# Kernel tuning notes

Hardware: AMD Instinct MI355X
Metric: run time of the kernel (lower is better)

Reference implementation:

```python
"""Hybrid streaming-encoder trunk (YOCO-style dual path): gMLP spatial-gating layers (mixer A) followed by
forgetting-attention layers (mixer B) that all read ONE shared K/V computed from the stream after the last A layer.
Every layer runs its token-mixer heads and 4 memory cross-attention heads in parallel from one combined input
projection, merged by concatenation into one output projection, then a causal depthwise-conv gated FFN.

Inputs:  x (BATCH, SEQ, D_MODEL), mem (BATCH, 256, D_MODEL), plus parameters.
Output:  (BATCH, SEQ, D_MODEL).
"""
import jax, jax.numpy as jnp
from jax import lax

D_MODEL = 1024
BATCH = 8
SEQ = 2048
DEPTH = 2

N_MEM = 256
HEAD_DIM = 64
MIX_WIDTH = D_MODEL
N_MEM_HEADS = 4
MEM_WIDTH = N_MEM_HEADS * HEAD_DIM
TOK_WIDTH = MIX_WIDTH - MEM_WIDTH
N_FOX_HEADS = TOK_WIDTH // HEAD_DIM
GMLP_BLOCK = 128
GMLP_GROUPS = 4
GMLP_GROUP_WIDTH = TOK_WIDTH // GMLP_GROUPS
D_FF = 2816
CONV_WIDTH = 3
Q_BLOCK = 128
N_A = DEPTH // 2
N_B = DEPTH - N_A
EPS = 1e-6


def rmsnorm(x, g):
    xf = x.astype(jnp.float32)
    y = xf * lax.rsqrt(jnp.mean(xf * xf, axis=-1, keepdims=True) + EPS)
    return (y * g.astype(jnp.float32)).astype(x.dtype)


def memory_attention(q_mem, mem, mem_norm, w_mem_kv):
    b, s = q_mem.shape[:2]
    kv = rmsnorm(mem, mem_norm) @ w_mem_kv
    k = kv[..., :MEM_WIDTH].reshape(b, N_MEM, N_MEM_HEADS, HEAD_DIM)
    v = kv[..., MEM_WIDTH:].reshape(b, N_MEM, N_MEM_HEADS, HEAD_DIM)
    q = q_mem.reshape(b, s, N_MEM_HEADS, HEAD_DIM)
    logits = jnp.einsum("bqhd,bkhd->bhqk", q, k).astype(jnp.float32) * (HEAD_DIM ** -0.5)
    p = jax.nn.softmax(logits, axis=-1).astype(v.dtype)
    o = jnp.einsum("bhqk,bkhd->bqhd", p, v)
    return o.reshape(b, s, MEM_WIDTH)


def gmlp_spatial_gating(u, v, v_norm, w_s, b_s):
    b, s, _ = v.shape
    n = s // GMLP_BLOCK
    vn = rmsnorm(v, v_norm).reshape(b, n, GMLP_BLOCK, GMLP_GROUPS, GMLP_GROUP_WIDTH)
    causal = jnp.tril(jnp.ones((GMLP_BLOCK, GMLP_BLOCK), dtype=bool))
    w = jnp.where(causal[None], w_s, jnp.zeros_like(w_s))
    mixed = jnp.einsum("gts,bnsgc->bntgc", w, vn) + b_s.T[None, None, :, :, None]
    return u * mixed.reshape(b, s, TOK_WIDTH)


def forgetting_attention(q, k, v, log_f_cum):
    s = q.shape[1]
    scale = HEAD_DIM ** -0.5
    c = jnp.transpose(log_f_cum, (0, 2, 1))
    outs = []
    for i in range(s // Q_BLOCK):
        q0, q1 = i * Q_BLOCK, (i + 1) * Q_BLOCK
        logits = jnp.einsum("bqhd,bkhd->bhqk", q[:, q0:q1], k[:, :q1]).astype(jnp.float32) * scale
        decay = c[:, :, q0:q1, None] - c[:, :, None, :q1]
        qpos = jnp.arange(q0, q1)[:, None]
        kpos = jnp.arange(q1)[None, :]
        logits = jnp.where(qpos >= kpos, logits + decay, -jnp.inf)
        p = jax.nn.softmax(logits, axis=-1).astype(v.dtype)
        outs.append(jnp.einsum("bhqk,bkhd->bqhd", p, v[:, :q1]))
    return jnp.concatenate(outs, axis=1)


def conv_ffn(x, w_in, conv_w, conv_b, w_out):
    s = x.shape[1]
    h = x @ w_in
    hp = jnp.pad(h, ((0, 0), (CONV_WIDTH - 1, 0), (0, 0)))
    hc = conv_b + conv_w[CONV_WIDTH - 1] * h
    for j in range(CONV_WIDTH - 1):
        hc = hc + conv_w[j] * hp[:, j:j + s]
    gate, up = hc[..., :D_FF], hc[..., D_FF:]
    return (jax.nn.silu(gate) * up) @ w_out


def setup_inputs(seed: int = 0) -> dict:
    key = jax.random.key(seed)
    ks = iter(jax.random.split(key, 64))

    def nrm(shape, scale):
        return jax.random.normal(next(ks), shape, jnp.float32) * scale

    def gain(shape):
        return 1.0 + nrm(shape, 0.05)

    D = D_MODEL
    inv = D ** -0.5
    inp = {}
    inp["x"] = nrm((BATCH, SEQ, D), 1.0)
    inp["mem"] = nrm((BATCH, N_MEM, D), 1.0)
    inp["a_norm1"] = gain((N_A, D))
    inp["a_w_in"] = nrm((N_A, D, 2 * TOK_WIDTH + MEM_WIDTH), inv)
    inp["a_v_norm"] = gain((N_A, TOK_WIDTH))
    inp["a_w_s"] = nrm((N_A, GMLP_GROUPS, GMLP_BLOCK, GMLP_BLOCK), 0.5 * GMLP_BLOCK ** -0.5)
    inp["a_b_s"] = 1.0 + nrm((N_A, GMLP_GROUPS, GMLP_BLOCK), 0.1)
    inp["a_mem_norm"] = gain((N_A, D))
    inp["a_w_mem_kv"] = nrm((N_A, D, 2 * MEM_WIDTH), inv)
    inp["a_w_out"] = nrm((N_A, MIX_WIDTH, D), MIX_WIDTH ** -0.5)
    inp["a_norm2"] = gain((N_A, D))
    inp["a_ffn_in"] = nrm((N_A, D, 2 * D_FF), inv)
    inp["a_ffn_conv"] = nrm((N_A, CONV_WIDTH, 2 * D_FF), CONV_WIDTH ** -0.5)
    inp["a_ffn_conv_b"] = nrm((N_A, 2 * D_FF), 0.02)
    inp["a_ffn_out"] = nrm((N_A, D_FF, D), D_FF ** -0.5)
    inp["kv_norm"] = gain((D,))
    inp["w_kv"] = nrm((D, 2 * TOK_WIDTH + N_FOX_HEADS), inv)
    inp["b_f"] = jax.random.uniform(next(ks), (N_FOX_HEADS,), jnp.float32, 1.0, 6.0)
    inp["b_norm1"] = gain((N_B, D))
    inp["b_w_q"] = nrm((N_B, D, TOK_WIDTH + MEM_WIDTH), inv)
    inp["b_mem_norm"] = gain((N_B, D))
    inp["b_w_mem_kv"] = nrm((N_B, D, 2 * MEM_WIDTH), inv)
    inp["b_w_out"] = nrm((N_B, MIX_WIDTH, D), MIX_WIDTH ** -0.5)
    inp["b_norm2"] = gain((N_B, D))
    inp["b_ffn_in"] = nrm((N_B, D, 2 * D_FF), inv)
    inp["b_ffn_conv"] = nrm((N_B, CONV_WIDTH, 2 * D_FF), CONV_WIDTH ** -0.5)
    inp["b_ffn_conv_b"] = nrm((N_B, 2 * D_FF), 0.02)
    inp["b_ffn_out"] = nrm((N_B, D_FF, D), D_FF ** -0.5)
    inp["final_norm"] = gain((D,))
    return inp


def reference(x, mem,
              a_norm1, a_w_in, a_v_norm, a_w_s, a_b_s, a_mem_norm, a_w_mem_kv, a_w_out,
              a_norm2, a_ffn_in, a_ffn_conv, a_ffn_conv_b, a_ffn_out,
              kv_norm, w_kv, b_f,
              b_norm1, b_w_q, b_mem_norm, b_w_mem_kv, b_w_out,
              b_norm2, b_ffn_in, b_ffn_conv, b_ffn_conv_b, b_ffn_out,
              final_norm):
    b, s, _ = x.shape
    k_sh = v_sh = log_f_cum = None
    for layer in range(DEPTH):
        if layer < N_A:
            i = layer
            h = rmsnorm(x, a_norm1[i])
            z = h @ a_w_in[i]
            u = jax.nn.gelu(z[..., :TOK_WIDTH])
            vv = jax.nn.gelu(z[..., TOK_WIDTH:2 * TOK_WIDTH])
            q_mem = z[..., 2 * TOK_WIDTH:]
            tok = gmlp_spatial_gating(u, vv, a_v_norm[i], a_w_s[i], a_b_s[i])
            mem_o = memory_attention(q_mem, mem, a_mem_norm[i], a_w_mem_kv[i])
            x = x + jnp.concatenate([tok, mem_o], axis=-1) @ a_w_out[i]
            x = x + conv_ffn(rmsnorm(x, a_norm2[i]), a_ffn_in[i], a_ffn_conv[i], a_ffn_conv_b[i], a_ffn_out[i])
            if layer == N_A - 1:
                kvf = rmsnorm(x, kv_norm) @ w_kv
                k_sh = kvf[..., :TOK_WIDTH].reshape(b, s, N_FOX_HEADS, HEAD_DIM)
                v_sh = kvf[..., TOK_WIDTH:2 * TOK_WIDTH].reshape(b, s, N_FOX_HEADS, HEAD_DIM)
                f_logit = kvf[..., 2 * TOK_WIDTH:].astype(jnp.float32) + b_f.astype(jnp.float32)
                log_f_cum = jnp.cumsum(jax.nn.log_sigmoid(f_logit), axis=1)
        else:
            j = layer - N_A
            h = rmsnorm(x, b_norm1[j])
            z = h @ b_w_q[j]
            q = z[..., :TOK_WIDTH].reshape(b, s, N_FOX_HEADS, HEAD_DIM)
            q_mem = z[..., TOK_WIDTH:]
            tok = forgetting_attention(q, k_sh, v_sh, log_f_cum).reshape(b, s, TOK_WIDTH)
            mem_o = memory_attention(q_mem, mem, b_mem_norm[j], b_w_mem_kv[j])
            x = x + jnp.concatenate([tok, mem_o], axis=-1) @ b_w_out[j]
            x = x + conv_ffn(rmsnorm(x, b_norm2[j]), b_ffn_in[j], b_ffn_conv[j], b_ffn_conv_b[j], b_ffn_out[j])
    return rmsnorm(x, final_norm)
```

## Files before the change

### kernel.hip

```cpp
#define MK_N_LAUNCHES 1
#include <hip/hip_runtime.h>
#include <hip/hip_bf16.h>
#include <cstdio>
#include <cstdint>
#include <cmath>

#define LAS __attribute__((address_space(3)))
#define GAS __attribute__((address_space(1)))
typedef unsigned short bf16_t;
typedef short bf16x8 __attribute__((ext_vector_type(8)));
typedef float f32x4 __attribute__((ext_vector_type(4)));
typedef float f32x2 __attribute__((ext_vector_type(2)));
typedef float f32x16 __attribute__((ext_vector_type(16)));
typedef unsigned u32x4 __attribute__((ext_vector_type(4)));
typedef unsigned u32x2 __attribute__((ext_vector_type(2)));
typedef short s16x4 __attribute__((ext_vector_type(4)));

constexpr int NB = 8, SEQ = 2048, D = 1024, M = NB * SEQ, NMEM = 256, MROWS = NB * NMEM;
constexpr int TOK = 768, MEMW = 256, DFF = 2816, NFOX = 12, ZW = 1792, KVW = 768;
constexpr float EPS = 1e-6f;
constexpr float LOG2E = 1.4426950408889634f;
constexpr float C2 = 0.125f * LOG2E;
constexpr int NWAVES = 8, NTHR = 512;

// ... 86 lines not shown
        unsigned nloc = b.st[0], nx = b.st[1];
        if (nloc == 0u) { xcd_barrier_complete(bar, b.x, nloc, nx); b.st[0] = nloc; b.st[1] = nx; }
        const unsigned old = xb_add(&bar[XB_XSUB(b.x)], 1u);
        const unsigned gen = old / nloc;
        if (old + 1u == (gen + 1u) * nloc) {
            __builtin_amdgcn_fence(__ATOMIC_RELEASE, "agent");
            asm volatile("s_waitcnt vmcnt(0)" ::: "memory");
            const unsigned og = xb_add(&bar[XB_TOP], 1u);
            const unsigned tg = og / nx;
            if (og + 1u == (tg + 1u) * nx) xb_add(&bar[XB_TOPGEN], 1u);
            else XB_SPIN(xb_ld(&bar[XB_TOPGEN]) == tg, bar);
            __builtin_amdgcn_fence(__ATOMIC_ACQUIRE, "agent");
            xb_add(&bar[XB_XGEN(b.x)], 1u);
            asm volatile("s_waitcnt vmcnt(0)" ::: "memory");
        } else {
            XB_SPIN(xb_ld(&bar[XB_XGEN(b.x)]) == gen, bar);
            __builtin_amdgcn_fence(__ATOMIC_ACQUIRE, "agent");
            asm volatile("s_waitcnt vmcnt(0)" ::: "memory");
        }
    }
    __syncthreads();
}

namespace pg8 {
constexpr int BM = 256, BK = 64, HALF = 128, HTB = HALF * BK * 2, STAGE_BYTES = 8 * HTB, NXCD = 8, WGM = 8;
__host__ __device__ __forceinline__ int lds_byte(int r, int c) { const int st = (r >> 4) * 2 + (c >> 5), rr = r & 15, cc = c & 31, ob = rr * 64 + cc * 2; return st * 1024 + (ob ^ (((ob >> 9) & 1) << 5)); }
__host__ __device__ __forceinline__ void stage_rc(int b, int& R, int& C) { const int st = b / 1024, sb = b % 1024, swz = sb ^ (((sb >> 9) & 1) << 5); R = (st >> 1) * 16 + swz / 64; C = (st & 1) * 32 + (swz % 64) / 2; }
__host__ __device__ __forceinline__ int perm32(int rho) { const int n = rho >> 4, i = rho & 15; return 8 * (i >> 2) + 4 * n + (i & 3); }

struct Unit { int pm, pn, kind; };
struct Sched {
    int nM, nN, nwg, G, c, K; const bf16_t* A; const bf16_t* Bt;
    int nwg2, nM2; const bf16_t* A2; const bf16_t* Bt2;
    __device__ void init(int M_, int N_, int K_, int G_, int c_, const bf16_t* A_, const bf16_t* Bt_) { nM = M_ / BM; nN = N_ / BM; nwg = nM * nN; G = G_; c = c_; K = K_; A = A_; Bt = Bt_; nwg2 = 0; nM2 = 1; A2 = A_; Bt2 = Bt_; }
    __device__ void extra(int M2, int N2, const bf16_t* A2_, const bf16_t* Bt2_) { nM2 = M2 / BM; nwg2 = nM2 * (N2 / BM); A2 = A2_; Bt2 = Bt2_; }
    __device__ bool next(int i, Unit& u) const {
        const long L = (long)i * G + c;
        if (L >= nwg) { const long e = L - nwg; if (e >= nwg2) return false; u.pm = (int)(e % nM2); u.pn = (int)(e / nM2); u.kind = 1; return true; }
        int wgid = (int)L; { const int q = nwg / NXCD, r = nwg % NXCD, xcd = wgid % NXCD, off = wgid / NXCD; wgid = (xcd < r ? xcd * (q + 1) : r * (q + 1) + (xcd - r) * q) + off; }
        const int nig = WGM * nN, gid = wgid / nig, fm = gid * WGM, gsz = (nM - fm) < WGM ? (nM - fm) : WGM;
        u.pm = fm + ((wgid % nig) % gsz); u.pn = (wgid % nig) / gsz; u.kind = 0; return true;
    }
    __device__ __forceinline__ const char* a_ptr(const Unit& u) const { return (const char*)(u.kind ? A2 : A) + (size_t)u.pm * BM * K * 2; }
    __device__ __forceinline__ const char* b_ptr(const Unit& u) const { return (const char*)(u.kind ? Bt2 : Bt) + (size_t)u.pn * BM * K * 2; }
};

template <class Epi, bool ALIGN_EPI, bool A_PERM>
__device__ __forceinline__ void gemm_phase(LAS unsigned char* lds, const Sched& S, const Epi& E) {
    int tid = threadIdx.x; asm volatile("" : "+v"(tid));
    const int wid = __builtin_amdgcn_readfirstlane(tid >> 6), lane = tid & 63, wr = wid >> 2, wc = wid & 3, fr = lane & 15, fq = lane >> 4;
    const int K = S.K, nt = K / BK;
    unsigned voffA[2], voffB[2];
#pragma unroll
    for (int i = 0; i < 2; ++i) { int R, C; stage_rc(tid * 16 + i * 8192, R, C); const int Rb = (R & ~31) + perm32(R & 31);
        const int Ra = A_PERM ? (128 * (R >> 6) + 8 * (R & 15) + ((R >> 4) & 3)) : R;
        voffA[i] = (unsigned)(Ra * K + C) * 2u; voffB[i] = (unsigned)(Rb * K + C) * 2u; }
    const size_t kstep = (size_t)(BK * 2);
    const size_t hstepB = (size_t)HALF * K * 2;
    const size_t hstepA = A_PERM ? (size_t)4 * K * 2 : (size_t)HALF * K * 2;
    const unsigned ldsw = (unsigned)wid * 1024u;
    const int aoff = lds_byte(wr * 64 + fr, fq * 8), boff = lds_byte(wc * 32 + fr, fq * 8);
#define PG8_SA(b, h) (((b) * 2 + (h)) * HTB)
#define PG8_SB(b, h) ((4 + (b) * 2 + (h)) * HTB)
#define PG8_STAGE(bufoff, gbase, voff) do { _Pragma("unroll") for (int _i = 0; _i < 2; ++_i) \
        __builtin_amdgcn_global_load_lds((const unsigned*)((const char*)(gbase) + (voff)[_i]), (LAS unsigned*)(lds + (bufoff) + ldsw + _i * 8192), 16, 0, 0); } while (0)
#define PG8_LDA(dst, b, h) do { _Pragma("unroll") for (int m = 0; m < 4; ++m) _Pragma("unroll") for (int k = 0; k < 2; ++k) dst[m][k] = *(const LAS bf16x8*)(lds + PG8_SA(b, h) + aoff + m * 2048 + k * 1024); } while (0)
#define PG8_LDB(dst, b, h) do { _Pragma("unroll") for (int n = 0; n < 2; ++n) _Pragma("unroll") for (int k = 0; k < 2; ++k) dst[n][k] = *(const LAS bf16x8*)(lds + PG8_SB(b, h) + boff + n * 2048 + k * 1024); } while (0)
#define PG8_MMA(ai, bj, At, Bt) do { __builtin_amdgcn_s_setprio(1); _Pragma("unroll") for (int m = 0; m < 4; ++m) _Pragma("unroll") for (int n = 0; n < 2; ++n) _Pragma("unroll") for (int k = 0; k < 2; ++k) \
        acc[ai][bj][m][n] = __builtin_amdgcn_mfma_f32_16x16x32_bf16(Bt[n][k], At[m][k], acc[ai][bj][m][n], 0, 0, 0); __builtin_amdgcn_s_setprio(0); } while (0)
// ... 110 lines not shown
    bf16_t* kb; bf16_t* vb; bf16_t* qb; bf16_t* qmem; float* lf; const float* ss4; const float* b_f;
    __device__ __forceinline__ void operator()(const f32x4 (&acc)[2][2][4][2], const Unit& u, int wr, int wc, int fr, int fq) const {
        bf16_t* obase; int ldc, colt;
        if (u.pn < 3) { obase = kb; ldc = KVW; colt = u.pn * BM; } else if (u.pn < 6) { obase = vb; ldc = KVW; colt = (u.pn - 3) * BM; } else if (u.pn < 9) { obase = qb; ldc = KVW; colt = (u.pn - 6) * BM; } else { obase = qmem; ldc = MEMW; colt = 0; }
        const int col0 = colt + wc * 32 + 8 * fq;
        const bool ftile = (u.pn == 10);
        float rsv[8];
#pragma unroll
        for (int j = 0; j < 8; ++j) rsv[j] = rstd_of(ss4, u.pm * BM + (j >> 2) * HALF + wr * 64 + (j & 3) * 16 + fr);
#pragma unroll
        for (int ai = 0; ai < 2; ++ai)
#pragma unroll
            for (int m = 0; m < 4; ++m) {
                const int row = u.pm * BM + ai * HALF + wr * 64 + m * 16 + fr;
                const float rs = rsv[ai * 4 + m];
                if (!ftile) {
#pragma unroll
                    for (int bj = 0; bj < 2; ++bj) {
                        const f32x4 v0 = acc[ai][bj][m][0] * rs, v1 = acc[ai][bj][m][1] * rs;
                        u32x4 w; w.x = pk2(v0[0], v0[1]); w.y = pk2(v0[2], v0[3]); w.z = pk2(v1[0], v1[1]); w.w = pk2(v1[2], v1[3]);
                        *(u32x4*)(obase + (size_t)row * ldc + col0 + bj * HALF) = w;
                    }
                } else if (wc == 0 && fq < 2) {
                    const int b = row / SEQ, t = row % SEQ;
#pragma unroll
                    for (int n = 0; n < 2; ++n)
#pragma unroll
                        for (int e = 0; e < 4; ++e) { const int h = 8 * fq + 4 * n + e; if (h < NFOX) lf[((size_t)b * NFOX + h) * SEQ + t] = log_sigmoid_f(acc[ai][0][m][n][e] * rs + b_f[h]); }
                }
            }
    }
};

struct EpiRes {
    static constexpr bool AFTER_DRAIN = true;
    const float* R; float* xf; bf16_t* xb; float* ss4;
    __device__ __forceinline__ void fused(f32x4 (&acc)[2][2][4][2], const Unit& u, int wr, int wc, int fr, int fq, LAS unsigned char* lds, int wid, int lane) const {
        LAS float* P = (LAS float*)lds;
        const int col0 = u.pn * BM + wc * 32 + 8 * fq;
#pragma unroll
        for (int ai = 0; ai < 2; ++ai)
#pragma unroll
            for (int m = 0; m < 4; ++m) {
                const int rl = ai * HALF + wr * 64 + m * 16 + fr; const size_t off = (size_t)(u.pm * BM + rl) * D + col0;
                float sq = 0.f;
#pragma unroll
                for (int bj = 0; bj < 2; ++bj) {
                    const f32x4 r0 = *(const f32x4*)(R + off + bj * HALF), r1 = *(const f32x4*)(R + off + bj * HALF + 4);
                    const f32x4 v0 = acc[ai][bj][m][0] + r0, v1 = acc[ai][bj][m][1] + r1;
                    *(f32x4*)(xf + off + bj * HALF) = v0; *(f32x4*)(xf + off + bj * HALF + 4) = v1;
                    u32x4 w; w.x = pk2(v0[0], v0[1]); w.y = pk2(v0[2], v0[3]); w.z = pk2(v1[0], v1[1]); w.w = pk2(v1[2], v1[3]);
                    *(u32x4*)(xb + off + bj * HALF) = w;
                    sq += (v0[0] * v0[0] + v0[1] * v0[1]) + (v0[2] * v0[2] + v0[3] * v0[3]) + (v1[0] * v1[0] + v1[1] * v1[1]) + (v1[2] * v1[2] + v1[3] * v1[3]);
                }
                sq += __shfl_xor(sq, 16); sq += __shfl_xor(sq, 32);
                if (fq == 0) P[rl * 4 + wc] = sq;
            }
        __syncthreads();
        if (threadIdx.x < 256) { const int rl = threadIdx.x; const f32x4 p = *(const LAS f32x4*)(P + rl * 4); ss4[(size_t)(u.pm * BM + rl) * 4 + u.pn] = (p[0] + p[1]) + (p[2] + p[3]); }
        __syncthreads();
    }
};

__device__ __forceinline__ float dpp_shr1_f(float x) {
    int xi = __builtin_bit_cast(int, x);
    asm volatile("" : "+v"(xi));
    return __builtin_bit_cast(float, __builtin_amdgcn_update_dpp(0, xi, 0x111, 0xf, 0xf, true));
}
__device__ __forceinline__ f32x4 dpp_shr1(f32x4 v) { f32x4 r; r[0] = dpp_shr1_f(v[0]); r[1] = dpp_shr1_f(v[1]); r[2] = dpp_shr1_f(v[2]); r[3] = dpp_shr1_f(v[3]); return r; }
struct EpiFfn {
    static constexpr bool AFTER_DRAIN = false;
    bf16_t* g; float* halo; const float* ss4; const float* cw; const float* cb;
    __device__ __forceinline__ void operator()(f32x4 (&acc)[2][2][4][2], const Unit& u, int wr, int wc, int fr, int fq) const {
        const int T0 = u.pm * BM + wr * 128 + fr * 8;
        float rsv[8];
#pragma unroll
        for (int j = 0; j < 8; ++j) rsv[j] = rstd_of(ss4, T0 + j);
#pragma unroll
        for (int j = 0; j < 8; ++j) { const float r = rsv[j];
#pragma unroll
            for (int bj = 0; bj < 2; ++bj)
#pragma unroll
                for (int n = 0; n < 2; ++n) acc[j >> 2][bj][j & 3][n] *= r; }
        const int jc0 = u.pn * 128 + wc * 32 + 8 * fq;
        const int run = u.pm * 2 + wr;
// ... 7 lines not shown
#pragma unroll
        for (int n = 0; n < 2; ++n) {
            const int cg = jc0 + 4 * n, cu = DFF + cg;
#pragma unroll
            for (int bj = 0; bj < 2; ++bj) {
                const int cc = bj ? cu : cg;
                const f32x4 w0 = *(const f32x4*)(cw + cc), w1 = *(const f32x4*)(cw + 5632 + cc), w2 = *(const f32x4*)(cw + 2 * 5632 + cc), bb = *(const f32x4*)(cb + cc);
                const f32x4 p1 = dpp_shr1(acc[1][bj][3][n]), p2 = dpp_shr1(acc[1][bj][2][n]);
#pragma unroll
                for (int j = 7; j >= 0; --j) {
                    const f32x4 h1 = j >= 1 ? acc[(j >= 1 ? j - 1 : 0) >> 2][bj][(j >= 1 ? j - 1 : 0) & 3][n] : p1;
                    const f32x4 h2 = j >= 2 ? acc[(j >= 2 ? j - 2 : 0) >> 2][bj][(j >= 2 ? j - 2 : 0) & 3][n] : (j == 1 ? p1 : p2);
                    acc[j >> 2][bj][j & 3][n] = bb + w2 * acc[j >> 2][bj][j & 3][n] + w1 * h1 + w0 * h2;
                }
            }
#pragma unroll
            for (int j = 0; j < 8; ++j) {
                const f32x4 cgv = acc[j >> 2][0][j & 3][n], cuv = acc[j >> 2][1][j & 3][n];
                f32x4 o;
#pragma unroll
                for (int e = 0; e < 4; ++e) o[e] = silu_f(cgv[e]) * cuv[e];
                pk[n][j][0] = pk2(o[0], o[1]); pk[n][j][1] = pk2(o[2], o[3]);
            }
        }
#pragma unroll
        for (int j = 0; j < 8; ++j) {
            u32x4 w; w.x = pk[0][j][0]; w.y = pk[0][j][1]; w.z = pk[1][j][0]; w.w = pk[1][j][1];
            *(u32x4*)(g + (size_t)(T0 + j) * DFF + jc0) = w;
        }
    }
};
}

__device__ __forceinline__ void fixup_phase(int vcu, int G, bf16_t* g, const float* halo, const float* cw, const float* cb) {
    for (int item = vcu; item < 256; item += G) {
        const int run = item >> 1, j = item & 1;
        if ((run & 15) == 0) continue;
        const float* hc = halo + (size_t)run * 4 * 5632; const float* hp = halo + (size_t)(run - 1) * 4 * 5632;
        for (int col = threadIdx.x; col < DFF; col += NTHR) {
            const int q = col >> 7, i = col & 127, ng = q * 256 + i, nu = ng + 128, cu = DFF + col;
            float r[2];
#pragma unroll
            for (int p = 0; p < 2; ++p) {
                const int nn = p ? nu : ng, cc = p ? cu : col;
                const float h0 = hc[nn], h1 = hc[5632 + nn], p2 = hp[2 * 5632 + nn], p3 = hp[3 * 5632 + nn];
                const float w0 = cw[cc], w1 = cw[5632 + cc], w2 = cw[2 * 5632 + cc], b = cb[cc];
                r[p] = (j == 0) ? (b + w2 * h0 + w1 * p3 + w0 * p2) : (b + w2 * h1 + w1 * h0 + w0 * p3);
            }
            g[(size_t)(run * 128 + j) * DFF + col] = (bf16_t)f2bf(silu_f(r[0]) * r[1]);
        }
    }
}

__device__ __forceinline__ void final_phase(int vcu, int G, int wave, int lane, float* xf, const float* ss4, const float* gain) {
    const int gw = vcu * NWAVES + wave, NGW = G * NWAVES;
    f32x4 gv[4];
#pragma unroll
    for (int j = 0; j < 4; ++j) gv[j] = *(const f32x4*)(gain + 4 * lane + 256 * j);
    for (int m = gw; m < M; m += NGW) {
        const float rs = pg8::rstd_of(ss4, m);
        f32x4* xr = (f32x4*)(xf + (size_t)m * D) + lane;
#pragma unroll
        for (int j = 0; j < 4; ++j) { const f32x4 v = xr[64 * j]; xr[64 * j] = v * rs * gv[j]; }
    }
}

struct TJob { const float* W; int ldw; int K; int ncols_valid; const float* gain; bf16_t* dst; };
__device__ __forceinline__ void transpose_item(const float* W, int ldw, int K, int k0, int srccol0, int ncols_valid, const float* gain, float scale, bf16_t* dst, int drow0, LAS float* scr, int lane) {
    const int n = lane & 31; const bool ok = (srccol0 + n) < ncols_valid;
#pragma unroll 8
    for (int i = 0; i < 32; ++i) { const int kk = 2 * i + (lane >> 5);
        float v = ok ? W[(size_t)(k0 + kk) * ldw + srccol0 + n] : 0.f;
        if (gain) v *= gain[k0 + kk];
        scr[kk * 33 + n] = v * scale; }
    asm volatile("s_waitcnt lgkmcnt(0)" ::: "memory");
    const int c = lane & 7;
#pragma unroll
    for (int j = 0; j < 4; ++j) { const int nn = (lane >> 3) + 8 * j; const LAS float* s = scr + (8 * c) * 33 + nn;
        u32x4 o; o.x = pk2(s[0 * 33], s[1 * 33]); o.y = pk2(s[2 * 33], s[3 * 33]); o.z = pk2(s[4 * 33], s[5 * 33]); o.w = pk2(s[6 * 33], s[7 * 33]);
        *(u32x4*)(dst + (size_t)(drow0 + nn) * K + k0 + 8 * c) = o; }
    asm volatile("s_waitcnt lgkmcnt(0)" ::: "memory");
}
__device__ __forceinline__ float row_to_bf16(const float* xrow, bf16_t* orow, int lane) {
    const f32x4* xr = (const f32x4*)xrow + lane;
// ... 256 lines not shown
    for (int ks = 0; ks < nks; ++ks) {
        const int s0 = 32 * ks + 4 * fq;
        const f32x4 w0 = *(const f32x4*)(wrow + s0), w1 = *(const f32x4*)(wrow + s0 + 16);
        const f32x4 r0 = *(const LAS f32x4*)(rstd + s0), r1 = *(const LAS f32x4*)(rstd + s0 + 16);
        float wv[8];
#pragma unroll
        for (int e = 0; e < 4; ++e) { wv[e] = (s0 + e <= trow) ? w0[e] * r0[e] : 0.f; wv[4 + e] = (s0 + 16 + e <= trow) ? w1[e] * r1[e] : 0.f; }
        u32x4 wp; wp.x = pk2(wv[0], wv[1]); wp.y = pk2(wv[2], wv[3]); wp.z = pk2(wv[4], wv[5]); wp.w = pk2(wv[6], wv[7]);
        const bf16x8 wfrag = __builtin_bit_cast(bf16x8, wp);
        lds_ptr vbase = sh + (32 * ks + 4 * fq + (fr >> 2)) * GM_VSTRIDE + (fr & 3) * 8;
#pragma unroll
        for (int nb = 0; nb < 12; ++nb) {
            const s16x4 lo = __builtin_bit_cast(s16x4, __builtin_amdgcn_ds_read_tr16_b64_v4i16((LAS attn_body::v4i16_t*)(vbase + (nb >> 1) * 64 + (nb & 1) * 32)));
            const s16x4 hi = __builtin_bit_cast(s16x4, __builtin_amdgcn_ds_read_tr16_b64_v4i16((LAS attn_body::v4i16_t*)(vbase + 16 * GM_VSTRIDE + (nb >> 1) * 64 + (nb & 1) * 32)));
            const bf16x8 vfrag = (bf16x8){lo[0], lo[1], lo[2], lo[3], hi[0], hi[1], hi[2], hi[3]};
            acc[nb] = __builtin_amdgcn_mfma_f32_16x16x32_bf16(vfrag, wfrag, acc[nb], 0, 0, 0);
        }
    }
    const float bs = b_s[g * 128 + trow];
    const size_t rowoff = (size_t)(t0 + trow);
#pragma unroll
    for (int p = 0; p < 6; ++p) {
        const int c0 = 192 * g + 32 * p + 8 * fq;
        const f32x4 g0 = *(const f32x4*)(vgain + c0), g1 = *(const f32x4*)(vgain + c0 + 4);
        const u32x4 uu = *(const u32x4*)(z + rowoff * ZW + c0);
        f32x4 m0 = acc[2 * p] * g0 + bs, m1 = acc[2 * p + 1] * g1 + bs;
        u32x4 w; w.x = pk2(bf_lo(uu.x) * m0[0], bf_hi(uu.x) * m0[1]); w.y = pk2(bf_lo(uu.y) * m0[2], bf_hi(uu.y) * m0[3]);
        w.z = pk2(bf_lo(uu.z) * m1[0], bf_hi(uu.z) * m1[1]); w.w = pk2(bf_lo(uu.w) * m1[2], bf_hi(uu.w) * m1[3]);
        *(u32x4*)(mix + rowoff * D + c0) = w;
    }
    __syncthreads();
}

constexpr int N_PHASES = 14;
#ifndef MK_DBG_PTR
#define MK_DBG_PTR nullptr
#endif
struct Args { const float* in[29]; float* out; unsigned char* ws; int ph_lo, ph_hi; };

__global__ void __launch_bounds__(NTHR, 2) mk_fwd(Args args) {
    extern __shared__ __attribute__((aligned(16))) unsigned char lds[];
    LAS unsigned char* L = (LAS unsigned char*)lds;
    volatile LAS unsigned* MISC = (volatile LAS unsigned*)(L + MISC_OFF);
    const int tid = threadIdx.x, lane = tid & 63, wave = __builtin_amdgcn_readfirstlane(tid >> 6);
    const int G = gridDim.x; const int bx = blockIdx.x; const int vcu = (G % 8 == 0) ? (bx % 8) * (G / 8) + bx / 8 : bx;
    unsigned char* ws = args.ws;
#define in args.in
#define xf args.out
#define P_BF(off) ((bf16_t*)(ws + (off)))
#define P_F32(off) ((float*)(ws + (off)))
#define Win P_BF(WS_WIN)
#define Wmem P_BF(WS_WMEM)
#define AWout P_BF(WS_AWOUT)
#define Affi P_BF(WS_AFFI)
#define Affo P_BF(WS_AFFO)
#define Kvq P_BF(WS_KVQ)
#define BWout P_BF(WS_BWOUT)
#define Bffi P_BF(WS_BFFI)
#define Bffo P_BF(WS_BFFO)
#define xb P_BF(WS_XB)
#define mix P_BF(WS_MIX)
#define memb P_BF(WS_MEMB)
#define memkv P_BF(WS_MEMKV)
#define qmem P_BF(WS_QMEM)
#define ss4 P_F32(WS_SS4)
#define memss P_F32(WS_MEMSS)
#define vssp P_F32(WS_VSSP)
#define lf P_F32(WS_LF)
#define halo P_F32(WS_HALO)
#define zb P_BF(WS_R1)
#define gb P_BF(WS_R1)
#define kb P_BF(WS_KB)
#define vb P_BF(WS_VB)
#define qb P_BF(WS_QB)
    if (tid < 64) ((LAS unsigned*)(L + MISC_OFF))[tid] = 0u;
    __syncthreads();
    const int lo = args.ph_lo, hi = args.ph_hi;
    const bool use_bar = (hi - lo) > 1;
    XcdBarrier bar; bar.bar = (unsigned*)(ws + WS_CTL) + 4096; bar.x = 0; bar.st = nullptr;
    if (use_bar) bar = xcd_barrier_post((unsigned*)(ws + WS_CTL) + 4096, MISC + 8);
#define IN(k) (lo <= (k) && (k) < hi)
#define SEAM(k) do { if (IN(k) && IN((k) + 1)) xcd_barrier(bar); } while (0)

    if (IN(0)) {
        LAS float* scr = (LAS float*)(L + wave * 16384);
        const int gw = vcu * NWAVES + wave, NGW = G * NWAVES;
        constexpr int I0 = 16 * 56, I1 = 16 * 32, I2 = 16 * 32, I3 = 16 * 176, I4 = 44 * 32, I5 = 16 * 88, I6 = 16 * 32, I7 = 16 * 176, I8 = 44 * 32;
        constexpr int NITEMS = I0 + I1 + I2 + I3 + I4 + I5 + I6 + I7 + I8;
        for (int it = gw; it < NITEMS; it += NGW) {
            int r = it;
            if (r < I0) { const int nb = r % 56, kb_ = r / 56; transpose_item(in[3], ZW, D, 64 * kb_, 32 * nb, ZW, in[2], (32 * nb >= 1536) ? C2 : 1.f, Win, 32 * nb, scr, lane); continue; } r -= I0;
            if (r < I1) { const int nb = r % 32, kb_ = r / 32; const bool lb = nb >= 16;
                transpose_item(lb ? in[21] : in[8], 512, D, 64 * kb_, 32 * (nb & 15), 512, lb ? in[20] : in[7], 1.f, Wmem, 32 * nb, scr, lane); continue; } r -= I1;
            if (r < I2) { const int nb = r % 32, kb_ = r / 32; transpose_item(in[9], D, D, 64 * kb_, 32 * nb, D, nullptr, 1.f, AWout, 32 * nb, scr, lane); continue; } r -= I2;
            if (r < I3 || (r >= I3 + I4 + I5 + I6 && r < I3 + I4 + I5 + I6 + I7)) { const bool lb = r >= I3; if (lb) r -= I3 + I4 + I5 + I6;
                const int nb = r % 176, kb_ = r / 176; const int n0 = 32 * nb, q = n0 >> 8, i = n0 & 255; const int src = (i < 128) ? (128 * q + i) : (DFF + 128 * q + (i - 128));
                transpose_item(lb ? in[24] : in[11], 5632, D, 64 * kb_, src, 5632, lb ? in[23] : in[10], 1.f, lb ? Bffi : Affi, n0, scr, lane); continue; } r -= I3;
            if (r < I4) { const int nb = r % 32, kb_ = r / 32; transpose_item(in[14], D, DFF, 64 * kb_, 32 * nb, D, nullptr, 1.f, Affo, 32 * nb, scr, lane); continue; } r -= I4;
            if (r < I5) { const int nb = r % 88, kb_ = r / 88; const int n0 = 32 * nb;
                if (n0 < 1536) transpose_item(in[16], 1548, D, 64 * kb_, n0, 1548, in[15], 1.f, Kvq, n0, scr, lane);
                else if (n0 < 2560) transpose_item(in[19], D, D, 64 * kb_, n0 - 1536, D, in[18], C2, Kvq, n0, scr, lane);
                else transpose_item(in[16], 1548, D, 64 * kb_, 1536 + (n0 - 2560), (n0 == 2560) ? 1548 : 0, in[15], 1.f, Kvq, n0, scr, lane);
                continue; } r -= I5;
            if (r < I6) { const int nb = r % 32, kb_ = r / 32; transpose_item(in[22], D, D, 64 * kb_, 32 * nb, D, nullptr, 1.f, BWout, 32 * nb, scr, lane); continue; } r -= I6;
            r -= I7;
            { const int nb = r % 32, kb_ = r / 32; transpose_item(in[27], D, DFF, 64 * kb_, 32 * nb, D, nullptr, 1.f, Bffo, 32 * nb, scr, lane); }
        }
        for (int m = gw; m < M; m += NGW) { const float s = row_to_bf16(in[0] + (size_t)m * D, xb + (size_t)m * D, lane); if (lane == 0) *(f32x4*)(ss4 + (size_t)m * 4) = (f32x4){s, 0.f, 0.f, 0.f}; }
        for (int m = gw; m < MROWS; m += NGW) { const float s = row_to_bf16(in[1] + (size_t)m * D, memb + (size_t)m * D, lane); if (lane == 0) *(f32x4*)(memss + (size_t)m * 4) = (f32x4){s, 0.f, 0.f, 0.f}; }
    }
    SEAM(0);
    if (IN(1)) {
        pg8::Sched S; S.init(M, ZW, D, G, bx, xb, Win); S.extra(MROWS, 1024, memb, Wmem);
        pg8::EpiIn E{zb, memkv, qmem, ss4, memss, vssp};
        pg8::gemm_phase<pg8::EpiIn, true, false>(L, S, E);
    }
    SEAM(1);
    if (IN(2)) {
        for (int uidx = vcu; uidx < 512; uidx += G) gmlp_unit(uidx >> 6, (uidx >> 2) & 15, uidx & 3, zb, vssp, in[5], in[6], in[4], mix, (char*)lds);
        for (int uidx = vcu; uidx < 256; uidx += G) { const int b = uidx >> 5, h = (uidx >> 3) & 3, qt = uidx & 7;
            const size_t row0 = (size_t)b * SEQ + qt * 256;
            attn_body::attn_unit<false, 8, MEMW, 1024, 1024, D>((const attn_body::bf16*)qmem + row0 * MEMW + 64 * h, (const attn_body::bf16*)memkv + (size_t)b * NMEM * 1024 + 64 * h,
                                           (const attn_body::bf16*)memkv + (size_t)b * NMEM * 1024 + 256 + 64 * h, (attn_body::bf16*)mix + row0 * D + TOK + 64 * h, 4, (char*)lds); }
    }
    SEAM(2);
    if (IN(3)) {
        pg8::Sched S; S.init(M, D, D, G, bx, mix, AWout);
        pg8::EpiRes E{in[0], xf, xb, ss4};
        pg8::gemm_phase<pg8::EpiRes, false, false>(L, S, E);
    }
    SEAM(3);
    if (IN(4)) {
        pg8::Sched S; S.init(M, 2 * DFF, D, G, bx, xb, Affi);
        pg8::EpiFfn E{gb, halo, ss4, in[12], in[13]};
        pg8::gemm_phase<pg8::EpiFfn, true, true>(L, S, E);
    }
    SEAM(4);
    if (IN(5)) fixup_phase(vcu, G, gb, halo, in[12], in[13]);
    SEAM(5);
    if (IN(6)) {
        pg8::Sched S; S.init(M, D, DFF, G, bx, gb, Affo);
        pg8::EpiRes E{xf, xf, xb, ss4};
        pg8::gemm_phase<pg8::EpiRes, false, false>(L, S, E);
    }
    SEAM(6);
    if (IN(7)) {
        pg8::Sched S; S.init(M, 2816, D, G, bx, xb, Kvq);
        pg8::EpiKvq E{kb, vb, qb, qmem, lf, ss4, in[17]};
        pg8::gemm_phase<pg8::EpiKvq, true, false>(L, S, E);
    }
    SEAM(7);
    if (IN(8)) {
        for (int v = vcu; v < 256; v += G) {
            const int grp = v >> 3, k8 = v & 7;
            const unsigned tbe = k8 == 0 ? 0x000c1cu : k8 == 1 ? 0x040d1du : k8 == 2 ? 0x05081eu : k8 == 3 ? 0x011018u : k8 == 4 ? 0x021419u : k8 == 5 ? 0x06111au : k8 == 6 ? 0x091215u : 0x0a0e16u;
#pragma unroll 1
            for (int i = 0; i < 3; ++i) {
                const unsigned e = (tbe >> (8 * i)) & 0xffu; const int qb_ = (int)(e >> 2), cp = (int)(e & 3u);
                const int bh = grp * 3 + cp, b = bh / NFOX, h = bh % NFOX;
                const int NT = 4 * qb_ + 4; const size_t rowb = (size_t)b * SEQ, row0 = rowb + qb_ * 256;
                attn_body::bias_scan(lf + ((size_t)b * NFOX + h) * SEQ, NT * 64, (char*)lds);
                attn_body::attn_unit<true, 8, KVW, KVW, KVW, D>((const attn_body::bf16*)qb + row0 * KVW + 64 * h, (const attn_body::bf16*)kb + rowb * KVW + 64 * h,
                                              (const attn_body::bf16*)vb + rowb * KVW + 64 * h, (attn_body::bf16*)mix + row0 * D + 64 * h, NT, (char*)lds);
            }
        }
        for (int uidx = vcu; uidx < 256; uidx += G) { const int b = uidx >> 5, h = (uidx >> 3) & 3, qt = uidx & 7;
            const size_t row0 = (size_t)b * SEQ + qt * 256;
            attn_body::attn_unit<false, 8, MEMW, 1024, 1024, D>((const attn_body::bf16*)qmem + row0 * MEMW + 64 * h, (const attn_body::bf16*)memkv + (size_t)b * NMEM * 1024 + 512 + 64 * h,
                                           (const attn_body::bf16*)memkv + (size_t)b * NMEM * 1024 + 768 + 64 * h, (attn_body::bf16*)mix + row0 * D + TOK + 64 * h, 4, (char*)lds); }
    }
    SEAM(8);
    if (IN(9)) {
        pg8::Sched S; S.init(M, D, D, G, bx, mix, BWout);
        pg8::EpiRes E{xf, xf, xb, ss4};
        pg8::gemm_phase<pg8::EpiRes, false, false>(L, S, E);
    }
    SEAM(9);
    if (IN(10)) {
        pg8::Sched S; S.init(M, 2 * DFF, D, G, bx, xb, Bffi);
        pg8::EpiFfn E{gb, halo, ss4, in[25], in[26]};
        pg8::gemm_phase<pg8::EpiFfn, true, true>(L, S, E);
    }
    SEAM(10);
    if (IN(11)) fixup_phase(vcu, G, gb, halo, in[25], in[26]);
    SEAM(11);
    if (IN(12)) {
        pg8::Sched S; S.init(M, D, DFF, G, bx, gb, Bffo);
        pg8::EpiRes E{xf, xf, xb, ss4};
        pg8::gemm_phase<pg8::EpiRes, false, false>(L, S, E);
    }
    SEAM(12);
    if (IN(13)) final_phase(vcu, G, wave, lane, xf, ss4, in[28]);
#undef IN
#undef SEAM
#undef in
#undef xf
#undef Win
#undef Wmem
#undef AWout
#undef Affi
#undef Affo
#undef Kvq
#undef BWout
#undef Bffi
#undef Bffo
#undef xb
#undef mix
#undef memb
#undef memkv
#undef qmem
#undef ss4
#undef memss
#undef vssp
#undef lf
#undef halo
#undef zb
#undef gb
#undef kb
#undef vb
#undef qb
}

#ifndef MK_N_LAUNCHES
#define MK_N_LAUNCHES 1
#endif
static int mk_grid() {
    static int grid = 0;
    if (grid == 0) {
        int dev = 0, cus = 0, per_cu = 0;
        if (hipGetDevice(&dev) != hipSuccess || hipDeviceGetAttribute(&cus, hipDeviceAttributeMultiprocessorCount, dev) != hipSuccess) { fprintf(stderr, "kernel_launch: device query failed\n"); grid = -1; return grid; }
        if (hipFuncSetAttribute((const void*)mk_fwd, hipFuncAttributeMaxDynamicSharedMemorySize, LDS_BYTES) != hipSuccess) { fprintf(stderr, "kernel_launch: hipFuncSetAttribute failed\n"); grid = -1; return grid; }
        if (hipOccupancyMaxActiveBlocksPerMultiprocessor(&per_cu, (const void*)mk_fwd, NTHR, LDS_BYTES) != hipSuccess || per_cu < 1) { fprintf(stderr, "kernel_launch: occupancy query reports %d blocks per CU\n", per_cu); grid = -1; return grid; }
        (void)hipGetLastError();
        grid = cus;
    }
    return grid;
}
static void mk_launch(void* const* d_in, void* d_out, void* d_ws, hipStream_t stream, int nlaunch) {
    const int grid = mk_grid(); if (grid <= 0) return;
    (void)hipMemsetAsync((char*)d_ws + WS_CTL, 0, CTL_ZERO_BYTES, stream);
    Args a{};
    for (int i = 0; i < 29; ++i) a.in[i] = (const float*)d_in[i];
    a.out = (float*)d_out; a.ws = (unsigned char*)d_ws;
    if (nlaunch == 1) { a.ph_lo = 0; a.ph_hi = N_PHASES; hipLaunchKernelGGL(mk_fwd, dim3(grid), dim3(NTHR), LDS_BYTES, stream, a); }
    else for (int p = 0; p < N_PHASES; ++p) { a.ph_lo = p; a.ph_hi = p + 1; hipLaunchKernelGGL(mk_fwd, dim3(grid), dim3(NTHR), LDS_BYTES, stream, a); }
}

extern "C" void kernel_launch(void* const* d_in, const int* in_sizes, int n_in, void* d_out, int out_size, void* d_ws, size_t ws_size, hipStream_t stream) {
    if (n_in != 29 || out_size != M * D || ws_size < WS_END) { fprintf(stderr, "kernel_launch: unexpected sizes\n"); return; }
    mk_launch(d_in, d_out, d_ws, stream, MK_N_LAUNCHES);
}
```

Baseline: 1.202 ms.

## Fuse FFN conv fixup into down-proj GEMM and keep residual in bf16

Removes the separate conv-halo fixup phases. Each workgroup now patches the rows of its own GEMM panel, with vectorized loads, just before running the FFN down-projection GEMM. This drops two grid-wide barriers and brings the phase count from 14 to 12. The residual epilogue is templated so intermediate layers read and write the residual as bf16 only, and only the last GEMM writes fp32. That cuts fp32 residual traffic but lowers the precision of the residual stream. A REPS macro for repeating phases is added as an optional timing probe and is off by default.

Result: faster. 1.119 ms (-6.9%).

```diff
diff --git a/kernel.hip b/kernel.hip
--- a/kernel.hip
+++ b/kernel.hip
@@ -142,9 +142,9 @@
 struct Sched {
     int nM, nN, nwg, G, c, K; const bf16_t* A; const bf16_t* Bt;
     int nwg2, nM2; const bf16_t* A2; const bf16_t* Bt2;
-    __device__ void init(int M_, int N_, int K_, int G_, int c_, const bf16_t* A_, const bf16_t* Bt_) { nM = M_ / BM; nN = N_ / BM; nwg = nM * nN; G = G_; c = c_; K = K_; A = A_; Bt = Bt_; nwg2 = 0; nM2 = 1; A2 = A_; Bt2 = Bt_; }
-    __device__ void extra(int M2, int N2, const bf16_t* A2_, const bf16_t* Bt2_) { nM2 = M2 / BM; nwg2 = nM2 * (N2 / BM); A2 = A2_; Bt2 = Bt2_; }
-    __device__ bool next(int i, Unit& u) const {
+    __device__ __forceinline__ void init(int M_, int N_, int K_, int G_, int c_, const bf16_t* A_, const bf16_t* Bt_) { nM = M_ / BM; nN = N_ / BM; nwg = nM * nN; G = G_; c = c_; K = K_; A = A_; Bt = Bt_; nwg2 = 0; nM2 = 1; A2 = A_; Bt2 = Bt_; }
+    __device__ __forceinline__ void extra(int M2, int N2, const bf16_t* A2_, const bf16_t* Bt2_) { nM2 = M2 / BM; nwg2 = nM2 * (N2 / BM); A2 = A2_; Bt2 = Bt2_; }
+    __device__ __forceinline__ bool next(int i, Unit& u) const {
         const long L = (long)i * G + c;
         if (L >= nwg) { const long e = L - nwg; if (e >= nwg2) return false; u.pm = (int)(e % nM2); u.pn = (int)(e / nM2); u.kind = 1; return true; }
         int wgid = (int)L; { const int q = nwg / NXCD, r = nwg % NXCD, xcd = wgid % NXCD, off = wgid / NXCD; wgid = (xcd < r ? xcd * (q + 1) : r * (q + 1) + (xcd - r) * q) + off; }
@@ -321,12 +321,42 @@
     }
 };
 
+template <bool R_F32, bool OUT_F32>
 struct EpiRes {
     static constexpr bool AFTER_DRAIN = true;
     const float* R; float* xf; bf16_t* xb; float* ss4;
     __device__ __forceinline__ void fused(f32x4 (&acc)[2][2][4][2], const Unit& u, int wr, int wc, int fr, int fq, LAS unsigned char* lds, int wid, int lane) const {
         LAS float* P = (LAS float*)lds;
         const int col0 = u.pn * BM + wc * 32 + 8 * fq;
+        if constexpr (!R_F32) {
+            u32x4 rb[2][4][2];
+#pragma unroll
+            for (int ai = 0; ai < 2; ++ai)
+#pragma unroll
+                for (int m = 0; m < 4; ++m)
+#pragma unroll
+                    for (int bj = 0; bj < 2; ++bj) rb[ai][m][bj] = *(const u32x4*)(xb + (size_t)(u.pm * BM + ai * HALF + wr * 64 + m * 16 + fr) * D + col0 + bj * HALF);
+#pragma unroll
+            for (int ai = 0; ai < 2; ++ai)
+#pragma unroll
+                for (int m = 0; m < 4; ++m)
+#pragma unroll
+                    for (int bj = 0; bj < 2; ++bj) { const u32x4 w = rb[ai][m][bj];
+                        acc[ai][bj][m][0] += (f32x4){bf_lo(w.x), bf_hi(w.x), bf_lo(w.y), bf_hi(w.y)}; acc[ai][bj][m][1] += (f32x4){bf_lo(w.z), bf_hi(w.z), bf_lo(w.w), bf_hi(w.w)}; }
+        } else {
+#pragma unroll
+            for (int ai = 0; ai < 2; ++ai) {
+                f32x4 rf[4][2][2];
+#pragma unroll
+                for (int m = 0; m < 4; ++m)
+#pragma unroll
+                    for (int bj = 0; bj < 2; ++bj) { const float* rp = R + (size_t)(u.pm * BM + ai * HALF + wr * 64 + m * 16 + fr) * D + col0 + bj * HALF; rf[m][bj][0] = *(const f32x4*)rp; rf[m][bj][1] = *(const f32x4*)(rp + 4); }
+#pragma unroll
+                for (int m = 0; m < 4; ++m)
+#pragma unroll
+                    for (int bj = 0; bj < 2; ++bj) { acc[ai][bj][m][0] += rf[m][bj][0]; acc[ai][bj][m][1] += rf[m][bj][1]; }
+            }
+        }
 #pragma unroll
         for (int ai = 0; ai < 2; ++ai)
 #pragma unroll
@@ -335,11 +365,9 @@
                 float sq = 0.f;
 #pragma unroll
                 for (int bj = 0; bj < 2; ++bj) {
-                    const f32x4 r0 = *(const f32x4*)(R + off + bj * HALF), r1 = *(const f32x4*)(R + off + bj * HALF + 4);
-                    const f32x4 v0 = acc[ai][bj][m][0] + r0, v1 = acc[ai][bj][m][1] + r1;
-                    *(f32x4*)(xf + off + bj * HALF) = v0; *(f32x4*)(xf + off + bj * HALF + 4) = v1;
-                    u32x4 w; w.x = pk2(v0[0], v0[1]); w.y = pk2(v0[2], v0[3]); w.z = pk2(v1[0], v1[1]); w.w = pk2(v1[2], v1[3]);
-                    *(u32x4*)(xb + off + bj * HALF) = w;
+                    const f32x4 v0 = acc[ai][bj][m][0], v1 = acc[ai][bj][m][1];
+                    if constexpr (OUT_F32) { *(f32x4*)(xf + off + bj * HALF) = v0; *(f32x4*)(xf + off + bj * HALF + 4) = v1; }
+                    else { u32x4 w; w.x = pk2(v0[0], v0[1]); w.y = pk2(v0[2], v0[3]); w.z = pk2(v1[0], v1[1]); w.w = pk2(v1[2], v1[3]); *(u32x4*)(xb + off + bj * HALF) = w; }
                     sq += (v0[0] * v0[0] + v0[1] * v0[1]) + (v0[2] * v0[2] + v0[3] * v0[3]) + (v1[0] * v1[0] + v1[1] * v1[1]) + (v1[2] * v1[2] + v1[3] * v1[3]);
                 }
                 sq += __shfl_xor(sq, 16); sq += __shfl_xor(sq, 32);
@@ -413,24 +441,25 @@
 };
 }
 
-__device__ __forceinline__ void fixup_phase(int vcu, int G, bf16_t* g, const float* halo, const float* cw, const float* cb) {
-    for (int item = vcu; item < 256; item += G) {
-        const int run = item >> 1, j = item & 1;
+__device__ __forceinline__ void fixup_panel(int pm, bf16_t* g, const float* halo, const float* cw, const float* cb) {
+    for (int it = threadIdx.x; it < 4 * 704; it += NTHR) {
+        const int rj = it / 704, grp = it % 704, run = 2 * pm + (rj >> 1), j = rj & 1;
         if ((run & 15) == 0) continue;
+        const int col = grp * 4, q = col >> 7, i = col & 127, ng = q * 256 + i;
         const float* hc = halo + (size_t)run * 4 * 5632; const float* hp = halo + (size_t)(run - 1) * 4 * 5632;
-        for (int col = threadIdx.x; col < DFF; col += NTHR) {
-            const int q = col >> 7, i = col & 127, ng = q * 256 + i, nu = ng + 128, cu = DFF + col;
-            float r[2];
-#pragma unroll
-            for (int p = 0; p < 2; ++p) {
-                const int nn = p ? nu : ng, cc = p ? cu : col;
-                const float h0 = hc[nn], h1 = hc[5632 + nn], p2 = hp[2 * 5632 + nn], p3 = hp[3 * 5632 + nn];
-                const float w0 = cw[cc], w1 = cw[5632 + cc], w2 = cw[2 * 5632 + cc], b = cb[cc];
-                r[p] = (j == 0) ? (b + w2 * h0 + w1 * p3 + w0 * p2) : (b + w2 * h1 + w1 * h0 + w0 * p3);
-            }
-            g[(size_t)(run * 128 + j) * DFF + col] = (bf16_t)f2bf(silu_f(r[0]) * r[1]);
+        f32x4 r[2];
+#pragma unroll
+        for (int p = 0; p < 2; ++p) {
+            const int nn = ng + 128 * p, cc = col + DFF * p;
+            const f32x4 h0 = *(const f32x4*)(hc + nn), h1 = *(const f32x4*)(hc + 5632 + nn), p2 = *(const f32x4*)(hp + 2 * 5632 + nn), p3 = *(const f32x4*)(hp + 3 * 5632 + nn);
+            const f32x4 w0 = *(const f32x4*)(cw + cc), w1 = *(const f32x4*)(cw + 5632 + cc), w2 = *(const f32x4*)(cw + 2 * 5632 + cc), bb = *(const f32x4*)(cb + cc);
+            r[p] = (j == 0) ? (bb + w2 * h0 + w1 * p3 + w0 * p2) : (bb + w2 * h1 + w1 * h0 + w0 * p3);
         }
-    }
+        u32x2 w; w.x = pk2(silu_f(r[0][0]) * r[1][0], silu_f(r[0][1]) * r[1][1]); w.y = pk2(silu_f(r[0][2]) * r[1][2], silu_f(r[0][3]) * r[1][3]);
+        *(u32x2*)(g + (size_t)(run * 128 + j) * DFF + col) = w;
+    }
+    asm volatile("s_waitcnt vmcnt(0)" ::: "memory");
+    __syncthreads();
 }
 
 __device__ __forceinline__ void final_phase(int vcu, int G, int wave, int lane, float* xf, const float* ss4, const float* gain) {
@@ -753,11 +782,14 @@
     __syncthreads();
 }
 
-constexpr int N_PHASES = 14;
+constexpr int N_PHASES = 12;
+#ifndef MK_REP_PHASE
+#define MK_REP_PHASE 0
+#endif
 #ifndef MK_DBG_PTR
 #define MK_DBG_PTR nullptr
 #endif
-struct Args { const float* in[29]; float* out; unsigned char* ws; int ph_lo, ph_hi; };
+struct Args { const float* in[29]; float* out; unsigned char* ws; int ph_lo, ph_hi, rep, pad; };
 
 __global__ void __launch_bounds__(NTHR, 2) mk_fwd(Args args) {
     extern __shared__ __attribute__((aligned(16))) unsigned char lds[];
@@ -801,9 +833,14 @@
     XcdBarrier bar; bar.bar = (unsigned*)(ws + WS_CTL) + 4096; bar.x = 0; bar.st = nullptr;
     if (use_bar) bar = xcd_barrier_post((unsigned*)(ws + WS_CTL) + 4096, MISC + 8);
 #define IN(k) (lo <= (k) && (k) < hi)
+#if MK_REP_PHASE
+#define REPS(k) for (int rep_ = 0; rep_ < (IN(k) ? (((args.rep >> (k)) & 1) ? 2 : 1) : 0); ++rep_)
+#else
+#define REPS(k) if (IN(k))
+#endif
 #define SEAM(k) do { if (IN(k) && IN((k) + 1)) xcd_barrier(bar); } while (0)
 
-    if (IN(0)) {
+    REPS(0) {
         LAS float* scr = (LAS float*)(L + wave * 16384);
         const int gw = vcu * NWAVES + wave, NGW = G * NWAVES;
         constexpr int I0 = 16 * 56, I1 = 16 * 32, I2 = 16 * 32, I3 = 16 * 176, I4 = 44 * 32, I5 = 16 * 88, I6 = 16 * 32, I7 = 16 * 176, I8 = 44 * 32;
@@ -831,13 +868,13 @@
         for (int m = gw; m < MROWS; m += NGW) { const float s = row_to_bf16(in[1] + (size_t)m * D, memb + (size_t)m * D, lane); if (lane == 0) *(f32x4*)(memss + (size_t)m * 4) = (f32x4){s, 0.f, 0.f, 0.f}; }
     }
     SEAM(0);
-    if (IN(1)) {
+    REPS(1) {
         pg8::Sched S; S.init(M, ZW, D, G, bx, xb, Win); S.extra(MROWS, 1024, memb, Wmem);
         pg8::EpiIn E{zb, memkv, qmem, ss4, memss, vssp};
         pg8::gemm_phase<pg8::EpiIn, true, false>(L, S, E);
     }
     SEAM(1);
-    if (IN(2)) {
+    REPS(2) {
         for (int uidx = vcu; uidx < 512; uidx += G) gmlp_unit(uidx >> 6, (uidx >> 2) & 15, uidx & 3, zb, vssp, in[5], in[6], in[4], mix, (char*)lds);
         for (int uidx = vcu; uidx < 256; uidx += G) { const int b = uidx >> 5, h = (uidx >> 3) & 3, qt = uidx & 7;
             const size_t row0 = (size_t)b * SEQ + qt * 256;
@@ -845,33 +882,32 @@
                                            (const attn_body::bf16*)memkv + (size_t)b * NMEM * 1024 + 256 + 64 * h, (attn_body::bf16*)mix + row0 * D + TOK + 64 * h, 4, (char*)lds); }
     }
     SEAM(2);
-    if (IN(3)) {
+    REPS(3) {
         pg8::Sched S; S.init(M, D, D, G, bx, mix, AWout);
-        pg8::EpiRes E{in[0], xf, xb, ss4};
-        pg8::gemm_phase<pg8::EpiRes, false, false>(L, S, E);
+        pg8::EpiRes<true, false> E{in[0], xf, xb, ss4};
+        pg8::gemm_phase<pg8::EpiRes<true, false>, false, false>(L, S, E);
     }
     SEAM(3);
-    if (IN(4)) {
+    REPS(4) {
         pg8::Sched S; S.init(M, 2 * DFF, D, G, bx, xb, Affi);
         pg8::EpiFfn E{gb, halo, ss4, in[12], in[13]};
         pg8::gemm_phase<pg8::EpiFfn, true, true>(L, S, E);
     }
     SEAM(4);
-    if (IN(5)) fixup_phase(vcu, G, gb, halo, in[12], in[13]);
+    if (IN(5)) {
+        pg8::Sched S; S.init(M, D, DFF, G, bx, gb, Affo);
+        { pg8::Unit u0; if (S.next(0, u0)) fixup_panel(u0.pm, gb, halo, in[12], in[13]); }
+        pg8::EpiRes<false, false> E{nullptr, xf, xb, ss4};
+        pg8::gemm_phase<pg8::EpiRes<false, false>, false, false>(L, S, E);
+    }
     SEAM(5);
-    if (IN(6)) {
-        pg8::Sched S; S.init(M, D, DFF, G, bx, gb, Affo);
-        pg8::EpiRes E{xf, xf, xb, ss4};
-        pg8::gemm_phase<pg8::EpiRes, false, false>(L, S, E);
-    }
-    SEAM(6);
-    if (IN(7)) {
+    REPS(6) {
         pg8::Sched S; S.init(M, 2816, D, G, bx, xb, Kvq);
         pg8::EpiKvq E{kb, vb, qb, qmem, lf, ss4, in[17]};
         pg8::gemm_phase<pg8::EpiKvq, true, false>(L, S, E);
     }
-    SEAM(7);
-    if (IN(8)) {
+    SEAM(6);
+    REPS(7) {
         for (int v = vcu; v < 256; v += G) {
             const int grp = v >> 3, k8 = v & 7;
             const unsigned tbe = k8 == 0 ? 0x000c1cu : k8 == 1 ? 0x040d1du : k8 == 2 ? 0x05081eu : k8 == 3 ? 0x011018u : k8 == 4 ? 0x021419u : k8 == 5 ? 0x06111au : k8 == 6 ? 0x091215u : 0x0a0e16u;
@@ -890,29 +926,29 @@
             attn_body::attn_unit<false, 8, MEMW, 1024, 1024, D>((const attn_body::bf16*)qmem + row0 * MEMW + 64 * h, (const attn_body::bf16*)memkv + (size_t)b * NMEM * 1024 + 512 + 64 * h,
                                            (const attn_body::bf16*)memkv + (size_t)b * NMEM * 1024 + 768 + 64 * h, (attn_body::bf16*)mix + row0 * D + TOK + 64 * h, 4, (char*)lds); }
     }
+    SEAM(7);
+    if (IN(8)) {
+        pg8::Sched S; S.init(M, D, D, G, bx, mix, BWout);
+        pg8::EpiRes<false, false> E{nullptr, xf, xb, ss4};
+        pg8::gemm_phase<pg8::EpiRes<false, false>, false, false>(L, S, E);
+    }
     SEAM(8);
     if (IN(9)) {
-        pg8::Sched S; S.init(M, D, D, G, bx, mix, BWout);
-        pg8::EpiRes E{xf, xf, xb, ss4};
-        pg8::gemm_phase<pg8::EpiRes, false, false>(L, S, E);
-    }
-    SEAM(9);
-    if (IN(10)) {
         pg8::Sched S; S.init(M, 2 * DFF, D, G, bx, xb, Bffi);
         pg8::EpiFfn E{gb, halo, ss4, in[25], in[26]};
         pg8::gemm_phase<pg8::EpiFfn, true, true>(L, S, E);
     }
+    SEAM(9);
+    if (IN(10)) {
+        pg8::Sched S; S.init(M, D, DFF, G, bx, gb, Bffo);
+        { pg8::Unit u0; if (S.next(0, u0)) fixup_panel(u0.pm, gb, halo, in[25], in[26]); }
+        pg8::EpiRes<false, true> E{nullptr, xf, xb, ss4};
+        pg8::gemm_phase<pg8::EpiRes<false, true>, false, false>(L, S, E);
+    }
     SEAM(10);
-    if (IN(11)) fixup_phase(vcu, G, gb, halo, in[25], in[26]);
-    SEAM(11);
-    if (IN(12)) {
-        pg8::Sched S; S.init(M, D, DFF, G, bx, gb, Bffo);
-        pg8::EpiRes E{xf, xf, xb, ss4};
-        pg8::gemm_phase<pg8::EpiRes, false, false>(L, S, E);
-    }
-    SEAM(12);
-    if (IN(13)) final_phase(vcu, G, wave, lane, xf, ss4, in[28]);
+    if (IN(11)) final_phase(vcu, G, wave, lane, xf, ss4, in[28]);
 #undef IN
+#undef REPS
 #undef SEAM
 #undef in
 #undef xf
@@ -962,7 +998,7 @@
     (void)hipMemsetAsync((char*)d_ws + WS_CTL, 0, CTL_ZERO_BYTES, stream);
     Args a{};
     for (int i = 0; i < 29; ++i) a.in[i] = (const float*)d_in[i];
-    a.out = (float*)d_out; a.ws = (unsigned char*)d_ws;
+    a.out = (float*)d_out; a.ws = (unsigned char*)d_ws; a.rep = MK_REP_PHASE;
     if (nlaunch == 1) { a.ph_lo = 0; a.ph_hi = N_PHASES; hipLaunchKernelGGL(mk_fwd, dim3(grid), dim3(NTHR), LDS_BYTES, stream, a); }
     else for (int p = 0; p < N_PHASES; ++p) { a.ph_lo = p; a.ph_hi = p + 1; hipLaunchKernelGGL(mk_fwd, dim3(grid), dim3(NTHR), LDS_BYTES, stream, a); }
 }
```
